# Performance work log

Hardware: AMD Instinct MI355X
Metric: run time of the kernel (lower is better)

Reference implementation:

```python
import jax
import jax.numpy as jnp
from jax import lax

D_MODEL = 1024
BATCH = 2
SEQ = 8192
DEPTH = 2
DEC_BATCH = 32
DEC_SEQ = 16
PAST_LEN = 4096

CHUNK = 64
N_EVEN = (DEPTH + 1) // 2
N_ODD = DEPTH // 2
HEAD_DIM = 64
N_Q_HEADS = 8
N_KV_HEADS = 2
Q_GROUP = N_Q_HEADS // N_KV_HEADS
WINDOW = 128
WIN_CHUNKS = -(-WINDOW // CHUNK)
SWA_ROWS = WIN_CHUNKS * CHUNK
BAND = (WIN_CHUNKS + 1) * CHUNK
ROPE_THETA = 10000.0
NEG = -1e30
D_LRU = 512
LRU_BLOCKS = 8
LRU_BW = D_LRU // LRU_BLOCKS
CONV_W = 4
LRU_C = 8.0
Q_W = N_Q_HEADS * HEAD_DIM
KV_W = N_KV_HEADS * HEAD_DIM
EVEN_IN = Q_W + 2 * KV_W + 2 * D_LRU
EVEN_MIX = Q_W + D_LRU
CHUNK_MLP = 128
D_C = D_MODEL
C_GROUPS = 8
C_GW = D_C // C_GROUPS
D_FF = 4 * D_MODEL
EPS = 1e-6


def rms_norm(x, g):
    xf = x.astype(jnp.float32)
    y = xf * lax.rsqrt(jnp.mean(xf * xf, axis=-1, keepdims=True) + EPS)
    return (y * g.astype(jnp.float32)).astype(x.dtype)


def layer_norm(x, g):
    xf = x.astype(jnp.float32)
    xc = xf - jnp.mean(xf, axis=-1, keepdims=True)
    y = xc * lax.rsqrt(jnp.mean(xc * xc, axis=-1, keepdims=True) + EPS)
    return (y * g.astype(jnp.float32)).astype(x.dtype)


def rope(x, pos):
    half = HEAD_DIM // 2
    inv = ROPE_THETA ** (-jnp.arange(half, dtype=jnp.float32) / half)
    ang = pos.astype(jnp.float32)[:, None] * inv[None, :]
    cos = jnp.cos(ang)[None, :, None, :]
    sin = jnp.sin(ang)[None, :, None, :]
    xf = x.astype(jnp.float32)
    x1, x2 = xf[..., :half], xf[..., half:]
    return jnp.concatenate([x1 * cos - x2 * sin, x2 * cos + x1 * sin], axis=-1).astype(x.dtype)


def softmax_with_sink(s, sink):
    sk = sink.astype(jnp.float32)[:, :, None, None]
    m = jnp.maximum(jnp.max(s, axis=-1, keepdims=True), sk)
    e = jnp.exp(s - m)
    return e / (jnp.sum(e, axis=-1, keepdims=True) + jnp.exp(sk - m))


def swa_banded(q, k, v, sinks):
    bsz, s_len = q.shape[:2]
    nc = s_len // CHUNK
    pad = WIN_CHUNKS * CHUNK
    kp = jnp.pad(k, ((0, 0), (pad, 0), (0, 0), (0, 0)))
    vp = jnp.pad(v, ((0, 0), (pad, 0), (0, 0), (0, 0)))

    def band(t):
        return jnp.concatenate(
            [t[:, j * CHUNK:j * CHUNK + s_len].reshape(bsz, nc, CHUNK, N_KV_HEADS, HEAD_DIM)
             for j in range(WIN_CHUNKS + 1)], axis=2)

    kb, vb = band(kp), band(vp)
    qb = q.reshape(bsz, nc, CHUNK, N_KV_HEADS, Q_GROUP, HEAD_DIM)
    s = jnp.einsum('bcqkgd,bcskd->bckgqs', qb, kb, preferred_element_type=jnp.float32) * (HEAD_DIM ** -0.5)
    key_chunk = jnp.arange(nc)[:, None] - WIN_CHUNKS + jnp.arange(BAND)[None, :] // CHUNK
    s = jnp.where((key_chunk >= 0)[None, :, None, None, None, :], s, NEG)
    p = softmax_with_sink(s, sinks.reshape(N_KV_HEADS, Q_GROUP))
    o = jnp.einsum('bckgqs,bcskd->bcqkgd', p.astype(v.dtype), vb)
    return o.reshape(bsz, s_len, Q_W)


def swa_step(q, kk, vv, sinks):
    bsz, t = q.shape[:2]
    qg = q.reshape(bsz, t, N_KV_HEADS, Q_GROUP, HEAD_DIM)
    s = jnp.einsum('btkgd,bskd->bkgts', qg, kk, preferred_element_type=jnp.float32) * (HEAD_DIM ** -0.5)
    p = softmax_with_sink(s, sinks.reshape(N_KV_HEADS, Q_GROUP))
    o = jnp.einsum('bkgts,bskd->btkgd', p.astype(vv.dtype), vv)
    return o.reshape(bsz, t, Q_W)


def causal_conv(xr, buf, w, b):
    t = xr.shape[1]
    xp = jnp.concatenate([buf.astype(xr.dtype), xr], axis=1)
    y = xp[:, 0:t] * w[0] + b
    for i in range(1, CONV_W):
        y = y + xp[:, i:i + t] * w[i]
    return y, xp[:, -(CONV_W - 1):]


def rg_lru(xc, h0, wa, ba, wx, bx, lam):
    bsz, t, _ = xc.shape
    xb = xc.reshape(bsz, t, LRU_BLOCKS, LRU_BW)
    r = jax.nn.sigmoid(jnp.einsum('btnc,ncd->btnd', xb, wa).reshape(bsz, t, D_LRU) + ba)
    gi = jax.nn.sigmoid(jnp.einsum('btnc,ncd->btnd', xb, wx).reshape(bsz, t, D_LRU) + bx)
    log_a = -LRU_C * r.astype(jnp.float32) * jax.nn.softplus(-lam.astype(jnp.float32))
    a = jnp.exp(log_a)
    bterm = jnp.sqrt(-jnp.expm1(2.0 * log_a)) * (gi * xc).astype(jnp.float32)
    bterm = bterm.at[:, 0].add(a[:, 0] * h0.astype(jnp.float32))

    def combine(lhs, rhs):
        a1, b1 = lhs
        a2, b2 = rhs
        return a1 * a2, a2 * b1 + b2

    _, h = lax.associative_scan(combine, (a, bterm), axis=1)
    return h.astype(xc.dtype), h[:, -1].astype(h0.dtype)


def even_mixer(x, pos, k_cache, v_cache, h0, conv_buf, w_in, q_g, k_g, sinks,
               conv_w, conv_b, wa, ba, wx, bx, lam, w_out):
    bsz, t, _ = x.shape
    h = x @ w_in
    o1 = Q_W
    o2 = o1 + KV_W
    o3 = o2 + KV_W
    o4 = o3 + D_LRU
    q = h[..., :o1].reshape(bsz, t, N_Q_HEADS, HEAD_DIM)
    k = h[..., o1:o2].reshape(bsz, t, N_KV_HEADS, HEAD_DIM)
    v = h[..., o2:o3].reshape(bsz, t, N_KV_HEADS, HEAD_DIM)
    xr = h[..., o3:o4]
    gr = h[..., o4:]
    q = rope(rms_norm(q, q_g), pos)
    k = rope(rms_norm(k, k_g), pos)
    if k_cache is None:
        att = swa_banded(q, k, v, sinks)
        new_k, new_v = k[:, -SWA_ROWS:], v[:, -SWA_ROWS:]
        h0 = jnp.zeros((bsz, D_LRU), x.dtype)
        conv_buf = jnp.zeros((bsz, CONV_W - 1, D_LRU), x.dtype)
    else:
        rows = k_cache.shape[1]
        kk = jnp.concatenate([k_cache.astype(k.dtype), k], axis=1)
        vv = jnp.concatenate([v_cache.astype(v.dtype), v], axis=1)
        att = swa_step(q, kk, vv, sinks)
        new_k, new_v = kk[:, -rows:], vv[:, -rows:]
    xc, new_buf = causal_conv(xr, conv_buf, conv_w, conv_b)
    hs, new_h = rg_lru(xc, h0, wa, ba, wx, bx, lam)
    rec = hs * jax.nn.gelu(gr)
    out = jnp.concatenate([att, rec], axis=-1) @ w_out
    return out, new_k, new_v, new_h, new_buf


def gmlp_mixer(x, w_in, v_g, ws, bs, w_out):
    bsz, t, _ = x.shape
    z = jax.nn.gelu(x @ w_in)
    u = z[..., :D_C]
    v = layer_norm(z[..., D_C:], v_g)
    rows = min(t, CHUNK_MLP)
    nc = t // rows
    mask = jnp.tril(jnp.ones((rows, rows), dtype=bool))
    w = jnp.where(mask[None], ws[:, :rows, :rows], 0.0)
    vb = v.reshape(bsz, nc, rows, C_GROUPS, C_GW)
    sv = jnp.einsum('gts,bcsgw->bctgw', w.astype(v.dtype), vb) + bs[:, :rows].T[None, None, :, :, None]
    out = (u * sv.reshape(bsz, t, D_C)) @ w_out
    return out, v


def channel_mlp(x, w1, w2):
    return jnp.square(jax.nn.relu(x @ w1)) @ w2


def setup_inputs(seed: int = 0) -> dict:
    key = jax.random.key(seed)
    ks = iter(jax.random.split(key, 40))

    def nrm(shape, scale):
        return scale * jax.random.normal(next(ks), shape, jnp.float32)

    e, o = N_EVEN, N_ODD
    u = jax.random.uniform(next(ks), (e, D_LRU), jnp.float32, 0.9, 0.999)
    sg = u ** (1.0 / LRU_C)
    lam = jnp.log(sg) - jnp.log1p(-sg)
    return {
        'x_prompt': nrm((BATCH, SEQ, D_MODEL), 1.0),
        'x_sample': nrm((DEC_BATCH, DEC_SEQ, D_MODEL), 1.0),
        'cache_swa_k': nrm((e, DEC_BATCH, SWA_ROWS, N_KV_HEADS, HEAD_DIM), 1.0),
        'cache_swa_v': nrm((e, DEC_BATCH, SWA_ROWS, N_KV_HEADS, HEAD_DIM), 1.0),
        'state_lru_h': nrm((e, DEC_BATCH, D_LRU), 0.5),
        'state_lru_conv': nrm((e, DEC_BATCH, CONV_W - 1, D_LRU), 1.0),
        'e_norm_g': 1.0 + nrm((e, D_MODEL), 0.02),
        'e_w_in': nrm((e, D_MODEL, EVEN_IN), D_MODEL ** -0.5),
        'e_q_norm_g': 1.0 + nrm((e, HEAD_DIM), 0.02),
        'e_k_norm_g': 1.0 + nrm((e, HEAD_DIM), 0.02),
        'e_sinks': nrm((e, N_Q_HEADS), 0.5),
        'e_conv_w': nrm((e, CONV_W, D_LRU), CONV_W ** -0.5),
        'e_conv_b': nrm((e, D_LRU), 0.02),
        'e_gate_a_w': nrm((e, LRU_BLOCKS, LRU_BW, LRU_BW), LRU_BW ** -0.5),
        'e_gate_a_b': nrm((e, D_LRU), 0.02),
        'e_gate_x_w': nrm((e, LRU_BLOCKS, LRU_BW, LRU_BW), LRU_BW ** -0.5),
        'e_gate_x_b': nrm((e, D_LRU), 0.02),
        'e_lru_lambda': lam,
        'e_w_out': nrm((e, EVEN_MIX, D_MODEL), EVEN_MIX ** -0.5),
        'o_norm_g': 1.0 + nrm((o, D_MODEL), 0.02),
        'o_w_in': nrm((o, D_MODEL, 2 * D_C), D_MODEL ** -0.5),
        'o_v_norm_g': 1.0 + nrm((o, D_C), 0.02),
        'o_spatial_w': nrm((o, C_GROUPS, CHUNK_MLP, CHUNK_MLP), CHUNK_MLP ** -0.5),
        'o_spatial_b': 1.0 + nrm((o, C_GROUPS, CHUNK_MLP), 0.02),
        'o_w_out': nrm((o, D_C, D_MODEL), D_C ** -0.5),
        'ffn_norm_g': 1.0 + nrm((DEPTH, D_MODEL), 0.02),
        'ffn_w1': nrm((DEPTH, D_MODEL, D_FF), D_MODEL ** -0.5),
        'ffn_w2': nrm((DEPTH, D_FF, D_MODEL), D_FF ** -0.5),
    }


def reference(x_prompt, x_sample, cache_swa_k, cache_swa_v, state_lru_h, state_lru_conv,
              e_norm_g, e_w_in, e_q_norm_g, e_k_norm_g, e_sinks, e_conv_w, e_conv_b,
              e_gate_a_w, e_gate_a_b, e_gate_x_w, e_gate_x_b, e_lru_lambda, e_w_out,
              o_norm_g, o_w_in, o_v_norm_g, o_spatial_w, o_spatial_b, o_w_out,
              ffn_norm_g, ffn_w1, ffn_w2):
    pos_p = jnp.arange(x_prompt.shape[1])
    pos_s = PAST_LEN + jnp.arange(x_sample.shape[1])
    yp, ys = x_prompt, x_sample
    kp_l, vp_l, hp_l, cp_l = [], [], [], []
    ks_l, vs_l, hs_l, cs_l = [], [], [], []
    gv_l = []
    for layer in range(DEPTH):
        if layer % 2 == 0:
            e = layer // 2
            ew = (e_w_in[e], e_q_norm_g[e], e_k_norm_g[e], e_sinks[e], e_conv_w[e], e_conv_b[e],
                  e_gate_a_w[e], e_gate_a_b[e], e_gate_x_w[e], e_gate_x_b[e], e_lru_lambda[e], e_w_out[e])
            mp, kpn, vpn, hpn, cpn = even_mixer(rms_norm(yp, e_norm_g[e]), pos_p, None, None, None, None, *ew)
            ms, ksn, vsn, hsn, csn = even_mixer(rms_norm(ys, e_norm_g[e]), pos_s, cache_swa_k[e], cache_swa_v[e],
                                                state_lru_h[e], state_lru_conv[e], *ew)
            kp_l.append(kpn)
            vp_l.append(vpn)
            hp_l.append(hpn)
            cp_l.append(cpn)
            ks_l.append(ksn)
            vs_l.append(vsn)
            hs_l.append(hsn)
            cs_l.append(csn)
        else:
            o = layer // 2
            ow = (o_w_in[o], o_v_norm_g[o], o_spatial_w[o], o_spatial_b[o], o_w_out[o])
            mp, _ = gmlp_mixer(rms_norm(yp, o_norm_g[o]), *ow)
            ms, vsn = gmlp_mixer(rms_norm(ys, o_norm_g[o]), *ow)
            gv_l.append(vsn)
        yp = yp + mp
        ys = ys + ms
        yp = yp + channel_mlp(rms_norm(yp, ffn_norm_g[layer]), ffn_w1[layer], ffn_w2[layer])
        ys = ys + channel_mlp(rms_norm(ys, ffn_norm_g[layer]), ffn_w1[layer], ffn_w2[layer])
    return (yp, ys,
            jnp.stack(kp_l), jnp.stack(vp_l), jnp.stack(hp_l), jnp.stack(cp_l),
            jnp.stack(ks_l), jnp.stack(vs_l), jnp.stack(hs_l), jnp.stack(cs_l),
            jnp.stack(gv_l))
```

## Files before the change

### kernel.hip

```cpp
#include <hip/hip_runtime.h>
#include <cstdio>
#include <cstdint>
#include <cmath>

#define LAS __attribute__((address_space(3)))
#define GAS __attribute__((address_space(1)))
typedef unsigned short bf16_t;
typedef short bf16x8 __attribute__((ext_vector_type(8)));
typedef short s16x4 __attribute__((ext_vector_type(4)));
typedef float f32x4 __attribute__((ext_vector_type(4)));
typedef float f32x2 __attribute__((ext_vector_type(2)));
typedef float f32x16 __attribute__((ext_vector_type(16)));
typedef unsigned u32x4 __attribute__((ext_vector_type(4)));
typedef unsigned u32x2 __attribute__((ext_vector_type(2)));
typedef __bf16 bf16x2_t __attribute__((ext_vector_type(2)));

constexpr int D = 1024, SEQ = 8192, NB = 2, MP = NB * SEQ, DB = 32, DS = 16, MS = DB * DS, M = MP + MS;
constexpr int EIN = 1792, FF = 4096, DL = 512, PAST = 4096;
constexpr int C_K = 512, C_V = 640, C_XR = 768, C_GR = 1280;
constexpr float EPS = 1e-6f;
constexpr float SCQ = 0.125f * 1.4426950408889634f;
constexpr float LOG2E = 1.4426950408889634f;

constexpr size_t MiB = 1u << 20;
// ... 487 lines not shown
        const int row = idx >> 3, ch = idx & 7;
        u32x4 kq = {0u, 0u, 0u, 0u}, vq = {0u, 0u, 0u, 0u};
        if (!SAMPLE) {
            const int t = (c - 2) * 64 + row;
            if (t >= 0) { const bf16_t* p = H1 + (size_t)(b * SEQ + t) * EIN + 64 * kh + 8 * ch; kq = *(const u32x4*)(p + C_K); vq = *(const u32x4*)(p + C_V); }
        } else {
            if (row < 128) { const size_t o = ((size_t)(b * 128 + row) * 2 + kh) * 64 + 8 * ch;
                const f32x4 k0 = *(const f32x4*)(a.in[2] + o), k1 = *(const f32x4*)(a.in[2] + o + 4), v0 = *(const f32x4*)(a.in[3] + o), v1 = *(const f32x4*)(a.in[3] + o + 4);
                kq = (u32x4){cvtpk(k0[0], k0[1]), cvtpk(k0[2], k0[3]), cvtpk(k1[0], k1[1]), cvtpk(k1[2], k1[3])};
                vq = (u32x4){cvtpk(v0[0], v0[1]), cvtpk(v0[2], v0[3]), cvtpk(v1[0], v1[1]), cvtpk(v1[2], v1[3])}; }
            else if (row < 144) { const bf16_t* p = H1 + (size_t)(MP + b * DS + (row - 128)) * EIN + 64 * kh + 8 * ch; kq = *(const u32x4*)(p + C_K); vq = *(const u32x4*)(p + C_V); }
        }
        *(LAS u32x4*)(lds + AT_KS + row * 128 + ((ch ^ (row & 7)) << 4)) = kq;
        LAS bf16_t* vt = (LAS bf16_t*)(lds + AT_VT) + row;
        const unsigned vw[4] = {vq.x, vq.y, vq.z, vq.w};
#pragma unroll
        for (int i = 0; i < 4; ++i) { vt[(8 * ch + 2 * i) * (AT_VTS / 2)] = (bf16_t)(vw[i] & 0xffffu); vt[(8 * ch + 2 * i + 1) * (AT_VTS / 2)] = (bf16_t)(vw[i] >> 16); }
    }
    __syncthreads();
    if (!SAMPLE || wave < 2) {
        const int ql = lane & 31, hi = lane >> 5;
        int qrow, head;
        if (!SAMPLE) { head = 4 * kh + (wave >> 1); qrow = b * SEQ + c * 64 + 32 * (wave & 1) + ql; }
        else { const int idx = 32 * wave + ql; head = 4 * kh + (idx >> 4); qrow = MP + b * DS + (idx & 15); }
        bf16x8 qf[4];
#pragma unroll
        for (int s = 0; s < 4; ++s) qf[s] = *(const bf16x8*)(H1 + (size_t)qrow * EIN + head * 64 + 16 * s + 8 * hi);
        const float sinkl = a.in[10][head] * LOG2E;
        f32x16 S[NKT];
        const int kt0 = SAMPLE ? 0 : (c >= 2 ? 0 : (2 - c) * 2);
#pragma unroll
        for (int kt = 0; kt < NKT; ++kt) {
            f32x16 acc = {};
#pragma unroll
            for (int s = 0; s < 4; ++s) {
                const bf16x8 kf = *(const LAS bf16x8*)(lds + AT_KS + (32 * kt + ql) * 128 + (((2 * s + hi) ^ (ql & 7)) << 4));
                acc = __builtin_amdgcn_mfma_f32_32x32x16_bf16(kf, qf[s], acc, 0, 0, 0);
            }
            if (!SAMPLE) { if (kt < kt0) {
#pragma unroll
                for (int r = 0; r < 16; ++r) acc[r] = -1e30f; } }
            else if (kt == NKT - 1) {
#pragma unroll
                for (int r = 8; r < 16; ++r) acc[r] = -1e30f; }
            S[kt] = acc;
        }
        float mx = sinkl;
#pragma unroll
        for (int kt = 0; kt < NKT; ++kt)
#pragma unroll
            for (int r = 0; r < 16; ++r) mx = fmaxf(mx, S[kt][r]);
        mx = fmaxf(mx, __shfl_xor(mx, 32));
        float ls = 0.f;
#pragma unroll
        for (int kt = 0; kt < NKT; ++kt)
#pragma unroll
            for (int r = 0; r < 16; ++r) { const float p = __builtin_amdgcn_exp2f(S[kt][r] - mx); S[kt][r] = p; ls += p; }
        ls += __shfl_xor(ls, 32);
        ls += __builtin_amdgcn_exp2f(sinkl - mx);
        const float inv = 1.0f / ls;
        f32x16 o[2] = {};
#pragma unroll
        for (int kt = 0; kt < NKT; ++kt)
#pragma unroll
            for (int s = 0; s < 2; ++s) {
                u32x4 pw; pw.x = cvtpk(S[kt][8 * s], S[kt][8 * s + 1]); pw.y = cvtpk(S[kt][8 * s + 2], S[kt][8 * s + 3]); pw.z = cvtpk(S[kt][8 * s + 4], S[kt][8 * s + 5]); pw.w = cvtpk(S[kt][8 * s + 6], S[kt][8 * s + 7]);
                const bf16x8 pf = __builtin_bit_cast(bf16x8, pw);
#pragma unroll
                for (int dt = 0; dt < 2; ++dt) {
                    const LAS unsigned char* vp = lds + AT_VT + (32 * dt + ql) * AT_VTS + (32 * kt + 16 * s + 4 * hi) * 2;
                    const u32x2 v0 = *(const LAS u32x2*)vp, v1 = *(const LAS u32x2*)(vp + 16);
                    const u32x4 vw = {v0.x, v0.y, v1.x, v1.y};
                    o[dt] = __builtin_amdgcn_mfma_f32_32x32x16_bf16(__builtin_bit_cast(bf16x8, vw), pf, o[dt], 0, 0, 0);
                }
            }
        bf16_t* orow = (bf16_t*)(a.ws + WS_AO) + (size_t)qrow * D + head * 64 + 4 * hi;
#pragma unroll
        for (int dt = 0; dt < 2; ++dt)
#pragma unroll
            for (int gq = 0; gq < 4; ++gq) {
                const u32x2 w = {cvtpk(o[dt][4 * gq] * inv, o[dt][4 * gq + 1] * inv), cvtpk(o[dt][4 * gq + 2] * inv, o[dt][4 * gq + 3] * inv)};
                *(u32x2*)(orow + 32 * dt + 8 * gq) = w;
            }
    }
    __syncthreads();
}

constexpr int LR_XC = 0;
constexpr int LR_XF = 16384;
constexpr int LR_A = 49152;
constexpr int LR_B = 81920;
constexpr int LR_SEG = 114688;
constexpr int LR_CAR = 118784;
template <bool APPLY, bool SAMPLE>
__device__ __forceinline__ void lru_unit(const Args& a, LAS unsigned char* lds, int b, int blk, int cg, int tid, int lane, int wave) {
    const bf16_t* H1 = (const bf16_t*)(a.ws + WS_H1);
    const int ch0 = 128 * cg;
    const size_t row0 = SAMPLE ? (size_t)(MP + b * DS) : (size_t)b * SEQ + (size_t)blk * 256;
    LAS float* XF = (LAS float*)(lds + LR_XF); LAS float* LA = (LAS float*)(lds + LR_A); LAS float* LB = (LAS float*)(lds + LR_B);
    LAS f32x2* SEG = (LAS f32x2*)(lds + LR_SEG); LAS float* CAR = (LAS float*)(lds + LR_CAR);
    const int ct = wave & 3, tt = wave >> 2, ql = lane & 31, hi = lane >> 5;
    const int nblk = 2 * cg + (ct >> 1), dofs = 32 * (ct & 1);
    bf16x8 wf[2][4];
#pragma unroll
    for (int gte = 0; gte < 2; ++gte)
#pragma unroll
        for (int s = 0; s < 4; ++s) wf[gte][s] = *(const bf16x8*)((const bf16_t*)(a.ws + WS_GATE) + (size_t)(gte * 8 + nblk) * 4096 + (dofs + ql) * 64 + 16 * s + 8 * hi);
    const int chw = ch0 + 32 * ct + ql;
    const float ba = a.in[14][chw], bx = a.in[16][chw], sp8 = ((const float*)(a.ws + WS_SP8))[chw];
    const int sch = tid & 127, seg = tid >> 7;
    float Aun = 1.f, Hun = 0.f;
    if (APPLY) {
        if (tid < 128) {
            float h;
            if (SAMPLE) h = a.in[4][b * DL + ch0 + tid];
            else { h = 0.f; const f32x2* cp = (const f32x2*)(a.ws + WS_CARRY) + (size_t)b * 32 * DL + ch0 + tid;
#pragma unroll 8
                for (int j = 0; j < 32; ++j) { const int jj = j < blk ? j : 0; const f32x2 ah = cp[(size_t)jj * DL]; const float A_ = j < blk ? ah.x : 1.f, H_ = j < blk ? ah.y : 0.f; h = A_ * h + H_; } }
            CAR[tid] = h;
        }
    }
    constexpr int NSUB = SAMPLE ? 1 : 4;
    for (int sc = 0; sc < NSUB; ++sc) {
        const int t0 = 64 * sc;
        for (int idx = tid; idx < 64 * 16; idx += NTHR) {
            const int tok = idx >> 4, c8 = idx & 15, ch = ch0 + 8 * c8;
            float xc[8];
            { const f32x4 b0 = *(const f32x4*)(a.in[12] + ch), b1 = *(const f32x4*)(a.in[12] + ch + 4);
              xc[0] = b0[0]; xc[1] = b0[1]; xc[2] = b0[2]; xc[3] = b0[3]; xc[4] = b1[0]; xc[5] = b1[1]; xc[6] = b1[2]; xc[7] = b1[3]; }
            const bool live = !SAMPLE || tok < DS;
#pragma unroll
            for (int i = 0; i < 4; ++i) {
                const int tl = t0 + tok - 3 + i;
                float xv[8];
                bool have = live;
                if (SAMPLE) {
                    if (tl < 0) { const float* p = a.in[5] + (size_t)(b * 3 + (3 + tl)) * DL + ch; const f32x4 p0 = *(const f32x4*)p, p1 = *(const f32x4*)(p + 4);
                        xv[0] = p0[0]; xv[1] = p0[1]; xv[2] = p0[2]; xv[3] = p0[3]; xv[4] = p1[0]; xv[5] = p1[1]; xv[6] = p1[2]; xv[7] = p1[3]; }
                    else { const u32x4 w = *(const u32x4*)(H1 + (row0 + (live ? tl : 0)) * EIN + C_XR + ch);
                        xv[0] = bflo(w.x); xv[1] = bfhi(w.x); xv[2] = bflo(w.y); xv[3] = bfhi(w.y); xv[4] = bflo(w.z); xv[5] = bfhi(w.z); xv[6] = bflo(w.w); xv[7] = bfhi(w.w); }
                } else {
                    const long tg = (long)blk * 256 + tl;
                    have = tg >= 0;
                    const u32x4 w = *(const u32x4*)(H1 + ((size_t)b * SEQ + (size_t)(have ? tg : 0)) * EIN + C_XR + ch);
                    xv[0] = bflo(w.x); xv[1] = bfhi(w.x); xv[2] = bflo(w.y); xv[3] = bfhi(w.y); xv[4] = bflo(w.z); xv[5] = bfhi(w.z); xv[6] = bflo(w.w); xv[7] = bfhi(w.w);
                }
                const f32x4 w0 = *(const f32x4*)(a.in[11] + i * DL + ch), w1 = *(const f32x4*)(a.in[11] + i * DL + ch + 4);
                const float wv[8] = {w0[0], w0[1], w0[2], w0[3], w1[0], w1[1], w1[2], w1[3]};
#pragma unroll
                for (int e = 0; e < 8; ++e) xc[e] += have ? xv[e] * wv[e] : 0.f;
            }
            if (!live) {
#pragma unroll
                for (int e = 0; e < 8; ++e) xc[e] = 0.f; }
            *(LAS f32x4*)(XF + tok * 128 + 8 * c8) = (f32x4){xc[0], xc[1], xc[2], xc[3]}; *(LAS f32x4*)(XF + tok * 128 + 8 * c8 + 4) = (f32x4){xc[4], xc[5], xc[6], xc[7]};
            *(LAS u32x4*)(lds + LR_XC + tok * 256 + ((c8 ^ (tok & 15)) << 4)) = (u32x4){cvtpk(xc[0], xc[1]), cvtpk(xc[2], xc[3]), cvtpk(xc[4], xc[5]), cvtpk(xc[6], xc[7])};
        }
        __syncthreads();
        {
            f32x16 ga = {}, gx = {};
#pragma unroll
            for (int s = 0; s < 4; ++s) {
                const int tok = 32 * tt + ql, c8 = 8 * (ct >> 1) + 2 * s + hi;
                const bf16x8 xa = *(const LAS bf16x8*)(lds + LR_XC + tok * 256 + ((c8 ^ (tok & 15)) << 4));
                ga = __builtin_amdgcn_mfma_f32_32x32x16_bf16(xa, wf[0][s], ga, 0, 0, 0);
                gx = __builtin_amdgcn_mfma_f32_32x32x16_bf16(xa, wf[1][s], gx, 0, 0, 0);
            }
#pragma unroll
            for (int r = 0; r < 16; ++r) {
                const int tok = 32 * tt + crow(r, hi), cl = 32 * ct + ql;
                const float rg = sigmoid_f(ga[r] + ba), ig = sigmoid_f(gx[r] + bx);
                const float la = -rg * sp8;
                const float av = __expf(la);
                const float bt = sqrtf(-expm1f(2.0f * la)) * (ig * XF[tok * 128 + cl]);
                LA[tok * 128 + cl] = av; LB[tok * 128 + cl] = bt;
            }
        }
        __syncthreads();
        if (!SAMPLE || seg == 0) {
            float P = 1.f, Hh = 0.f;
#pragma unroll
            for (int i = 0; i < 16; ++i) { const float av = LA[(16 * seg + i) * 128 + sch], bv = LB[(16 * seg + i) * 128 + sch]; Hh = av * Hh + bv; P *= av; }
            SEG[seg * 128 + sch] = (f32x2){P, Hh};
        }
        __syncthreads();
        if (!APPLY) {
            if (seg == 0) {
                float Ps = 1.f, Hs = 0.f;
#pragma unroll
                for (int s = 0; s < 4; ++s) { const f32x2 ph = SEG[s * 128 + sch]; Hs = ph.x * Hs + ph.y; Ps *= ph.x; }
                Hun = Ps * Hun + Hs; Aun *= Ps;
            }
        } else {
            if (!SAMPLE || seg == 0) {
                float h = CAR[sch];
#pragma unroll
                for (int s = 0; s < 3; ++s) if (s < seg) { const f32x2 ph = SEG[s * 128 + sch]; h = ph.x * h + ph.y; }
                const size_t rbase = row0 + (size_t)(SAMPLE ? 0 : t0) + 16 * seg;
                const bf16_t* gp = H1 + rbase * EIN + C_GR + ch0 + sch;
                bf16_t* op = (bf16_t*)(a.ws + WS_AO) + rbase * D + 512 + ch0 + sch;
#pragma unroll
                for (int i = 0; i < 16; ++i) {
                    const float av = LA[(16 * seg + i) * 128 + sch], bv = LB[(16 * seg + i) * 128 + sch];
                    h = av * h + bv;
                    const float gg = __uint_as_float((unsigned)gp[(size_t)i * EIN] << 16);
                    op[(size_t)i * D] = (bf16_t)(cvtpk(h * gg, 0.f) & 0xffffu);
                }
                if (SAMPLE) a.out[pg8::EpiIn::O_HS + (size_t)b * DL + ch0 + sch] = h;
                else if (seg == 3) { Hun = h; }
            }
            __syncthreads();
            if (!SAMPLE && seg == 3) CAR[sch] = Hun;
        }
        __syncthreads();
    }
    if (!APPLY) { if (seg == 0) ((f32x2*)(a.ws + WS_CARRY))[((size_t)b * 32 + blk) * DL + ch0 + sch] = (f32x2){Aun, Hun}; }
    else if (!SAMPLE && blk == 31 && seg == 3) a.out[pg8::EpiIn::O_HP + (size_t)b * DL + ch0 + sch] = Hun;
}

constexpr int GT_W = 0;
constexpr int GT_V = 32768;
constexpr int GT_ST = 65536;
constexpr int GT_VF = 66560;
__device__ __forceinline__ f32x2 ln_stats(const f32x2* lnp, int r) {
    const f32x4* p = (const f32x4*)(lnp + (size_t)r * 16); float s1 = 0.f, s2 = 0.f;
#pragma unroll
    for (int i = 0; i < 8; ++i) { const f32x4 v = p[i]; s1 += v[0] + v[2]; s2 += v[1] + v[3]; }
    const float mean = s1 * (1.0f / D), var = s2 * (1.0f / D) - mean * mean;
    return (f32x2){mean, __builtin_amdgcn_rsqf(fmaxf(var, 0.f) + EPS)};
}
__device__ __forceinline__ void gate_load_w(const Args& a, LAS unsigned char* lds, int g, int tid) {
    const bf16_t* W = (const bf16_t*)(a.ws + WS_SPW) + (size_t)g * 16384;
    for (int idx = tid; idx < 128 * 16; idx += NTHR) { const int t = idx >> 4, ch = idx & 15; *(LAS u32x4*)(lds + GT_W + t * 256 + ((ch ^ (t & 15)) << 4)) = *(const u32x4*)(W + t * 128 + 8 * ch); }
}
__device__ __forceinline__ void gate_unit(const Args& a, LAS unsigned char* lds, int j, int g, int tid, int lane, int wave) {
    const bf16_t* Z = (const bf16_t*)(a.ws + WS_Z);
    const f32x2* lnp = (const f32x2*)(a.ws + WS_LNP);
    LAS f32x2* ST = (LAS f32x2*)(lds + GT_ST);
    const size_t row0 = (size_t)j * 128;
    if (tid < 128) ST[tid] = ln_stats(lnp, (int)row0 + tid);
    __syncthreads();
    for (int idx = tid; idx < 128 * 16; idx += NTHR) {
        const int s = idx >> 4, cw = idx & 15;
        const u32x4 w = *(const u32x4*)(Z + (row0 + s) * 2048 + 1024 + g * 128 + 8 * cw);
        const f32x4 g0 = *(const f32x4*)(a.in[21] + g * 128 + 8 * cw), g1 = *(const f32x4*)(a.in[21] + g * 128 + 8 * cw + 4);
        const f32x2 st = ST[s];
        const float v[8] = {(bflo(w.x) - st.x) * st.y * g0[0], (bfhi(w.x) - st.x) * st.y * g0[1], (bflo(w.y) - st.x) * st.y * g0[2], (bfhi(w.y) - st.x) * st.y * g0[3],
                            (bflo(w.z) - st.x) * st.y * g1[0], (bfhi(w.z) - st.x) * st.y * g1[1], (bflo(w.w) - st.x) * st.y * g1[2], (bfhi(w.w) - st.x) * st.y * g1[3]};
#pragma unroll
        for (int i = 0; i < 8; ++i) { const int wv = 8 * cw + i; *(LAS bf16_t*)(lds + GT_V + wv * 256 + (((s >> 3) ^ (wv & 15)) << 4) + (s & 7) * 2) = (bf16_t)(cvtpk(v[i], 0.f) & 0xffffu); }
    }
    __syncthreads();
    const int wi = wave & 3, ql = lane & 31, hi = lane >> 5;
    const bf16_t* U = Z;
    bf16_t* O = (bf16_t*)(a.ws + WS_AO2);
#pragma unroll
    for (int q = 0; q < 2; ++q) {
        const int tj = (wave < 4) ? (q == 0 ? 0 : 3) : (q == 0 ? 1 : 2);
        f32x16 acc = {};
        for (int st = 0; st < 2 * (tj + 1); ++st) {
            const int wv = 32 * wi + ql, t = 32 * tj + ql, chk = 2 * st + hi;
            const bf16x8 af = *(const LAS bf16x8*)(lds + GT_V + wv * 256 + ((chk ^ (wv & 15)) << 4));
            const bf16x8 bf = *(const LAS bf16x8*)(lds + GT_W + t * 256 + ((chk ^ (t & 15)) << 4));
            acc = __builtin_amdgcn_mfma_f32_32x32x16_bf16(af, bf, acc, 0, 0, 0);
        }
        const int t = 32 * tj + ql; const float bs = a.in[23][g * 128 + t];
        const size_t r = row0 + t;
#pragma unroll
        for (int gq = 0; gq < 4; ++gq) {
            const int wv = 32 * wi + 8 * gq + 4 * hi;
            const u32x2 uw = *(const u32x2*)(U + r * 2048 + g * 128 + wv);
            const u32x2 ow = {cvtpk(bflo(uw.x) * (acc[4 * gq] + bs), bfhi(uw.x) * (acc[4 * gq + 1] + bs)), cvtpk(bflo(uw.y) * (acc[4 * gq + 2] + bs), bfhi(uw.y) * (acc[4 * gq + 3] + bs))};
            *(u32x2*)(O + r * D + g * 128 + wv) = ow;
        }
    }
    __syncthreads();
}
__device__ __forceinline__ void gate_unit_sample(const Args& a, LAS unsigned char* lds, int b, int g, int tid) {
    const bf16_t* Z = (const bf16_t*)(a.ws + WS_Z);
    const f32x2* lnp = (const f32x2*)(a.ws + WS_LNP);
    LAS float* VF = (LAS float*)(lds + GT_VF);
    const int t = tid >> 5, c4 = (tid & 31) * 4; const size_t r = (size_t)MP + b * DS + t;
    {
        const f32x2 st = ln_stats(lnp, (int)r);
        const u32x2 w = *(const u32x2*)(Z + r * 2048 + 1024 + g * 128 + c4);
        const f32x4 gv = *(const f32x4*)(a.in[21] + g * 128 + c4);
        const f32x4 v = {(bflo(w.x) - st.x) * st.y * gv[0], (bfhi(w.x) - st.x) * st.y * gv[1], (bflo(w.y) - st.x) * st.y * gv[2], (bfhi(w.y) - st.x) * st.y * gv[3]};
        *(LAS f32x4*)(VF + t * 128 + c4) = v;
        *(f32x4*)(a.out + pg8::EpiIn::O_GV + ((size_t)b * DS + t) * D + g * 128 + c4) = v;
    }
    __syncthreads();
    {
        const float bs = a.in[23][g * 128 + t];
        f32x4 sv = {bs, bs, bs, bs};
        const float* wrow = a.in[22] + ((size_t)g * 128 + t) * 128;
        for (int s = 0; s <= t; ++s) { const float w = wrow[s]; sv += w * *(const LAS f32x4*)(VF + s * 128 + c4); }
        const u32x2 uw = *(const u32x2*)(Z + r * 2048 + g * 128 + c4);
        const u32x2 ow = {cvtpk(bflo(uw.x) * sv[0], bfhi(uw.x) * sv[1]), cvtpk(bflo(uw.y) * sv[2], bfhi(uw.y) * sv[3])};
        *(u32x2*)((bf16_t*)(a.ws + WS_AO2) + r * D + g * 128 + c4) = ow;
    }
    __syncthreads();
}

__global__ void __launch_bounds__(NTHR, 2) mk_fwd(Args args) {
    extern __shared__ __attribute__((aligned(16))) unsigned char lds_raw[];
    LAS unsigned char* lds = (LAS unsigned char*)lds_raw;
    volatile LAS unsigned* MISC = (volatile LAS unsigned*)(lds + MISC_OFF);
    const int tid = threadIdx.x, lane = tid & 63, wave = __builtin_amdgcn_readfirstlane(tid >> 6);
    const int G = gridDim.x; const int bx = blockIdx.x; const int vcu = (G % 8 == 0) ? (bx % 8) * (G / 8) + bx / 8 : bx;
    gu32* ctl = (gu32*)(args.ws + WS_CTL);
    for (int u = tid; u < (LDS_BYTES - LDSCTL_OFF) / 4; u += NTHR) ((LAS unsigned*)(lds + LDSCTL_OFF))[u] = 0u;
    __syncthreads();
    XcdBarrier bar; bar.bar = (unsigned*)(ctl + CW_BAR) + args.li * XCD_BAR_WORDS; bar.x = 0; bar.st = nullptr;
    if (N_LAUNCHES != PER_PHASE) bar = xcd_barrier_post((unsigned*)(ctl + CW_BAR) + args.li * XCD_BAR_WORDS, MISC + 8);
#define GRID_BAR() do { if (N_LAUNCHES != PER_PHASE) xcd_barrier(bar); } while (0)
    const int lo = args.ph_lo, hi_ = args.ph_hi;
#define IN(k) (lo <= (k) && (k) < hi_)
#define BOTH(k) (IN(k) && IN((k) + 1))
    unsigned char* ws = args.ws;
    bf16_t* YA = (bf16_t*)(ws + WS_YA); bf16_t* YB = (bf16_t*)(ws + WS_YB); bf16_t* HID = (bf16_t*)(ws + WS_BIG);
    float* SSQ = (float*)(ws + WS_SSQ);

    if (IN(0)) { p0_prologue(args, lds, vcu, G, tid, lane, wave); if (BOTH(0)) GRID_BAR(); }

    if (IN(1)) {
        pg8::Gemm g{(const bf16_t*)(ws + WS_XB), (const bf16_t*)(ws + WS_WIN_E), M, EIN, D}; pg8::StaticOrder S; S.init(M, EIN, G, bx);
        pg8::EpiIn E{(bf16_t*)(ws + WS_H1), (const float*)(ws + WS_RS0), (const f32x4*)(ws + WS_ROPE), args.in[8], args.in[9], args.out};
        pg8::gemm_phase<pg8::EpiIn, pg8::StaticOrder, true, true>(lds + RING_OFF, g, S, E);
        if (BOTH(1)) GRID_BAR();
    }
    if (IN(2)) {
        for (int u = vcu; u < 256; u += G) lru_unit<false, false>(args, lds, u >> 7, (u >> 2) & 31, u & 3, tid, lane, wave);
        __syncthreads();
        for (int u = vcu; u < 512; u += G) attn_unit<false>(args, lds, u >> 8, (u >> 1) & 127, u & 1, tid, lane, wave);
        for (int u = vcu; u < 64; u += G) attn_unit<true>(args, lds, u >> 1, 0, u & 1, tid, lane, wave);
        for (int u = vcu - 64; u >= 0 && u < 128; u += G) lru_unit<true, true>(args, lds, u >> 2, 0, u & 3, tid, lane, wave);
        if (BOTH(2)) GRID_BAR();
    }
    if (IN(3)) {
        for (int u = vcu; u < 256; u += G) lru_unit<true, false>(args, lds, u >> 7, (u >> 2) & 31, u & 3, tid, lane, wave);
        if (BOTH(3)) GRID_BAR();
    }
    if (IN(4)) {
        pg8::Gemm g{(const bf16_t*)(ws + WS_AO), (const bf16_t*)(ws + WS_WOUT_E), M, D, D}; pg8::StaticOrder S; S.init(M, D, G, bx);
        pg8::EpiRes<true> E{args.in[0], args.in[1], nullptr, YA, SSQ};
        pg8::gemm_phase<pg8::EpiRes<true>, pg8::StaticOrder, true, true>(lds + RING_OFF, g, S, E);
        if (BOTH(4)) GRID_BAR();
    }
    if (IN(5)) {
        pg8::Gemm g{YA, (const bf16_t*)(ws + WS_W1A), M, FF, D}; pg8::StaticOrder S; S.init(M, FF, G, bx);
        pg8::EpiAct<0> E{SSQ, HID, FF, nullptr};
        pg8::gemm_phase<pg8::EpiAct<0>, pg8::StaticOrder, true, true>(lds + RING_OFF, g, S, E);
        if (BOTH(5)) GRID_BAR();
    }
    if (IN(6)) {
        pg8::Gemm g{HID, (const bf16_t*)(ws + WS_W2A), M, D, FF}; pg8::StaticOrder S; S.init(M, D, G, bx);
        pg8::EpiRes<false> E{nullptr, nullptr, YA, YB, SSQ};
        pg8::gemm_phase<pg8::EpiRes<false>, pg8::StaticOrder, true, true>(lds + RING_OFF, g, S, E);
        if (BOTH(6)) GRID_BAR();
    }
    if (IN(7)) {
        pg8::Gemm g{YB, (const bf16_t*)(ws + WS_WIN_O), M, 2 * D, D}; pg8::StaticOrder S; S.init(M, 2 * D, G, bx);
        pg8::EpiAct<1> E{SSQ, (bf16_t*)(ws + WS_Z), 2 * D, (f32x2*)(ws + WS_LNP)};
        pg8::gemm_phase<pg8::EpiAct<1>, pg8::StaticOrder, true, true>(lds + RING_OFF, g, S, E);
        if (BOTH(7)) GRID_BAR();
    }
    if (IN(8)) {
        const int g = vcu & 7;
        gate_load_w(args, lds, g, tid);
        __syncthreads();
        for (int j = vcu >> 3; j < 128; j += G / 8) gate_unit(args, lds, j, g, tid, lane, wave);
        for (int u = vcu; u < 256; u += G) gate_unit_sample(args, lds, u >> 3, u & 7, tid);
        if (BOTH(8)) GRID_BAR();
    }
    if (IN(9)) {
        pg8::Gemm g{(const bf16_t*)(ws + WS_AO2), (const bf16_t*)(ws + WS_WOUT_O), M, D, D}; pg8::StaticOrder S; S.init(M, D, G, bx);
        pg8::EpiRes<false> E{nullptr, nullptr, YB, YA, SSQ};
        pg8::gemm_phase<pg8::EpiRes<false>, pg8::StaticOrder, true, true>(lds + RING_OFF, g, S, E);
        if (BOTH(9)) GRID_BAR();
    }
    if (IN(10)) {
        pg8::Gemm g{YA, (const bf16_t*)(ws + WS_W1B), M, FF, D}; pg8::StaticOrder S; S.init(M, FF, G, bx);
        pg8::EpiAct<0> E{SSQ, HID, FF, nullptr};
        pg8::gemm_phase<pg8::EpiAct<0>, pg8::StaticOrder, true, true>(lds + RING_OFF, g, S, E);
        if (BOTH(10)) GRID_BAR();
    }
    if (IN(11)) {
        pg8::Gemm g{HID, (const bf16_t*)(ws + WS_W2B), M, D, FF}; pg8::StaticOrder S; S.init(M, D, G, bx);
        pg8::EpiOut E{YA, args.out};
        pg8::gemm_phase<pg8::EpiOut, pg8::StaticOrder, true, true>(lds + RING_OFF, g, S, E);
    }
#undef IN
#undef BOTH
#undef GRID_BAR
}

extern "C" void kernel_launch(void* const* d_in, const int* in_sizes, int n_in, void* d_out, int out_size, void* d_ws, size_t ws_size, hipStream_t stream) {
    static int grid = 0;
    if (grid == 0) {
        if (n_in != 28 || ws_size < WS_END) { fprintf(stderr, "kernel_launch: expected 28 inputs and >= %zu bytes of workspace; got %d, %zu\n", (size_t)WS_END, n_in, ws_size); grid = -1; return; }
        int dev = 0, cus = 0, per_cu = 0;
        if (hipGetDevice(&dev) != hipSuccess || hipDeviceGetAttribute(&cus, hipDeviceAttributeMultiprocessorCount, dev) != hipSuccess) { grid = -1; return; }
        if (hipFuncSetAttribute((const void*)mk_fwd, hipFuncAttributeMaxDynamicSharedMemorySize, LDS_BYTES) != hipSuccess) { fprintf(stderr, "kernel_launch: hipFuncSetAttribute failed\n"); grid = -1; return; }
        if (hipOccupancyMaxActiveBlocksPerMultiprocessor(&per_cu, (const void*)mk_fwd, NTHR, LDS_BYTES) != hipSuccess || per_cu < 1) fprintf(stderr, "kernel_launch: occupancy query reports %d\n", per_cu);
        (void)hipGetLastError();
        grid = cus;
        if (grid > 256) grid = 256;
        grid &= ~7;
    }
    if (grid <= 0) return;
    (void)hipMemsetAsync((char*)d_ws + WS_CTL, 0, CTL_ZERO_BYTES, stream);
    Args a{};
    for (int i = 0; i < 28; ++i) a.in[i] = (const float*)d_in[i];
    a.out = (float*)d_out; a.ws = (unsigned char*)d_ws;
    if (N_LAUNCHES == 1) { a.ph_lo = 0; a.ph_hi = PER_PHASE; a.li = 0; hipLaunchKernelGGL(mk_fwd, dim3(grid), dim3(NTHR), LDS_BYTES, stream, a); }
    else { for (int li = 0; li < PER_PHASE; ++li) { a.ph_lo = li; a.ph_hi = li + 1; a.li = 0; hipLaunchKernelGGL(mk_fwd, dim3(grid), dim3(NTHR), LDS_BYTES, stream, a); } }
}
```

Baseline: 1.194 ms.

## Split sample rows into separate small-tile GEMM path with split-K tiles

Each GEMM phase now runs the large persistent GEMM over only the prompt rows and handles the 512 sample rows with a separate small-tile GEMM. That GEMM uses 32/64-row tiles, split-K across waves and an LDS reduction, and carries its own epilogues for rope/QK-norm, residual, activation and output. The aim is to cut tile-quantization waste and load imbalance from the sample rows padding out large tiles. In the first GEMM the tail tiles are steered to otherwise idle blocks. The cost is duplicated epilogue logic and extra per-tile synchronization in the small path.

```diff
diff --git a/kernel.hip b/kernel.hip
--- a/kernel.hip
+++ b/kernel.hip
@@ -813,6 +813,151 @@
     __syncthreads();
 }
 
+
+namespace sg {
+constexpr int P_OFF = 98304, RS_OFF = RING_BYTES + 1024;
+template <int BMS, int BNS> struct Cfg { static constexpr int NT = (BMS / 32) * (BNS / 32), NKG = 8 / NT, KS = 8 / NKG, NCH = (BMS + BNS) * 16 / NTHR, BUF = (BMS + BNS) * 256; };
+template <int BMS, int BNS>
+__device__ __forceinline__ void load_c(LAS unsigned char* lds, int row, int c8, float (&v)[8]) {
+    using C = Cfg<BMS, BNS>;
+    const int tt = (row >> 5) * (BNS / 32) + (c8 >> 2);
+    const LAS float* p = (const LAS float*)(lds + P_OFF + tt * 4096) + (row & 31) * 32 + (c8 & 3) * 8;
+    f32x4 a = *(const LAS f32x4*)p, b = *(const LAS f32x4*)(p + 4);
+#pragma unroll
+    for (int kg = 1; kg < C::NKG; ++kg) { a += *(const LAS f32x4*)(p + kg * C::NT * 1024); b += *(const LAS f32x4*)(p + kg * C::NT * 1024 + 4); }
+    v[0] = a[0]; v[1] = a[1]; v[2] = a[2]; v[3] = a[3]; v[4] = b[0]; v[5] = b[1]; v[6] = b[2]; v[7] = b[3];
+}
+__device__ __forceinline__ u32x4 pack8(const float (&o)[8]) { return (u32x4){cvtpk(o[0], o[1]), cvtpk(o[2], o[3]), cvtpk(o[4], o[5]), cvtpk(o[6], o[7])}; }
+__device__ __forceinline__ void unpack8(const u32x4 w, float (&o)[8]) { o[0] = bflo(w.x); o[1] = bfhi(w.x); o[2] = bflo(w.y); o[3] = bfhi(w.y); o[4] = bflo(w.z); o[5] = bfhi(w.z); o[6] = bflo(w.w); o[7] = bfhi(w.w); }
+
+struct SIn {
+    bf16_t* H1; const float* rs0; const f32x4* rope; const float* qg; const float* kg; float* out;
+    __device__ __forceinline__ void prep(LAS unsigned char*, int, int) const {}
+    __device__ __forceinline__ void item(LAS unsigned char* lds, int tm, int tn, int row, int c8, const float (&v)[8]) const {
+        const int rr = tm * 64 + row, r = MP + rr, b = rr >> 4, t = rr & 15; const float rs = rs0[r];
+        const int kind = tn < 8 ? 0 : (tn < 10 ? 1 : (tn < 12 ? 2 : (tn < 20 ? 3 : 4)));
+        float o[8];
+        if (kind <= 1) {
+            float ss = 0.f;
+#pragma unroll
+            for (int e = 0; e < 8; ++e) { const float x = v[e] * rs; ss += x * x; }
+            ss += __shfl_xor(ss, 1); ss += __shfl_xor(ss, 2); ss += __shfl_xor(ss, 4);
+            const float sc = rs * __builtin_amdgcn_rsqf(ss * (1.0f / 64.0f) + EPS);
+            float pv[8]; load_c<64, 64>(lds, row, c8 ^ 4, pv);
+            const float* g = kind == 0 ? qg : kg; const int d0 = 8 * c8, dp = 8 * (c8 ^ 4);
+            const f32x4* cs = rope + (size_t)(PAST + t) * 16 + (d0 & 31) / 2;
+            const f32x4 g0 = *(const f32x4*)(g + d0), g1 = *(const f32x4*)(g + d0 + 4), h0 = *(const f32x4*)(g + dp), h1 = *(const f32x4*)(g + dp + 4);
+            const float go[8] = {g0[0], g0[1], g0[2], g0[3], g1[0], g1[1], g1[2], g1[3]}, gp[8] = {h0[0], h0[1], h0[2], h0[3], h1[0], h1[1], h1[2], h1[3]};
+            const float sgn = c8 < 4 ? -1.f : 1.f;
+#pragma unroll
+            for (int q = 0; q < 4; ++q) { const f32x4 c = cs[q];
+                { const float xo = v[2 * q] * sc * go[2 * q], xp = pv[2 * q] * sc * gp[2 * q]; o[2 * q] = xo * c[0] + sgn * xp * c[1]; }
+                { const float xo = v[2 * q + 1] * sc * go[2 * q + 1], xp = pv[2 * q + 1] * sc * gp[2 * q + 1]; o[2 * q + 1] = xo * c[2] + sgn * xp * c[3]; } }
+        } else if (kind == 4) {
+#pragma unroll
+            for (int e = 0; e < 8; ++e) o[e] = gelu_t(v[e] * rs);
+        } else {
+#pragma unroll
+            for (int e = 0; e < 8; ++e) o[e] = v[e] * rs;
+        }
+        float ob[8]; const float qs = kind == 0 ? SCQ : 1.0f;
+#pragma unroll
+        for (int e = 0; e < 8; ++e) ob[e] = o[e] * qs;
+        *(u32x4*)(H1 + (size_t)r * EIN + 64 * tn + 8 * c8) = pack8(ob);
+        float* dst = nullptr;
+        if (kind == 1 || kind == 2) dst = out + (kind == 1 ? pg8::EpiIn::O_KS : pg8::EpiIn::O_VS) + ((size_t)(b * 128 + 112 + t) * 2 + (tn & 1)) * 64 + 8 * c8;
+        else if (kind == 3 && t >= DS - 3) dst = out + pg8::EpiIn::O_CS + (size_t)(b * 3 + (t - (DS - 3))) * 512 + (tn - 12) * 64 + 8 * c8;
+        if (dst) { *(f32x4*)dst = (f32x4){o[0], o[1], o[2], o[3]}; *(f32x4*)(dst + 4) = (f32x4){o[4], o[5], o[6], o[7]}; }
+    }
+};
+template <bool RES_F32> struct SRes {
+    const float* xs; const bf16_t* rb; bf16_t* Y; float* ssq;
+    __device__ __forceinline__ void prep(LAS unsigned char*, int, int) const {}
+    __device__ __forceinline__ void item(LAS unsigned char*, int tm, int tn, int row, int c8, const float (&v)[8]) const {
+        const int rr = tm * 32 + row, r = MP + rr, col = 64 * tn + 8 * c8; float res[8];
+        if (RES_F32) { const f32x4 a = *(const f32x4*)(xs + (size_t)rr * D + col), b = *(const f32x4*)(xs + (size_t)rr * D + col + 4); res[0] = a[0]; res[1] = a[1]; res[2] = a[2]; res[3] = a[3]; res[4] = b[0]; res[5] = b[1]; res[6] = b[2]; res[7] = b[3]; }
+        else unpack8(*(const u32x4*)(rb + (size_t)r * D + col), res);
+        float y[8], s = 0.f;
+#pragma unroll
+        for (int e = 0; e < 8; ++e) { y[e] = res[e] + v[e]; s += y[e] * y[e]; }
+        s += __shfl_xor(s, 1); s += __shfl_xor(s, 2); s += __shfl_xor(s, 4);
+        if (c8 == 0) ssq[(size_t)r * 16 + tn] = s;
+        *(u32x4*)(Y + (size_t)r * D + col) = pack8(y);
+    }
+};
+template <int ACT, int BMS, int BNS> struct SAct {
+    const float* ssq; bf16_t* O; int ldc; f32x2* lnp;
+    __device__ __forceinline__ void prep(LAS unsigned char* lds, int tm, int tid) const { if (tid < BMS) ((LAS float*)(lds + RS_OFF))[tid] = pg8::row_rs(ssq, MP + tm * BMS + tid); }
+    __device__ __forceinline__ void item(LAS unsigned char* lds, int tm, int tn, int row, int c8, const float (&v)[8]) const {
+        const int r = MP + tm * BMS + row, col = BNS * tn + 8 * c8; const float rs = ((const LAS float*)(lds + RS_OFF))[row];
+        float o[8], s1 = 0.f, s2 = 0.f;
+#pragma unroll
+        for (int e = 0; e < 8; ++e) { const float x = v[e] * rs; if (ACT == 0) { const float a = fmaxf(x, 0.f); o[e] = a * a; } else { o[e] = gelu_t(x); s1 += o[e]; s2 += o[e] * o[e]; } }
+        *(u32x4*)(O + (size_t)r * ldc + col) = pack8(o);
+        if (ACT == 1) { s1 += __shfl_xor(s1, 1); s1 += __shfl_xor(s1, 2); s1 += __shfl_xor(s1, 4); s2 += __shfl_xor(s2, 1); s2 += __shfl_xor(s2, 2); s2 += __shfl_xor(s2, 4);
+            if ((c8 & 7) == 0 && col >= 1024) lnp[(size_t)r * 16 + (col >> 6) - 16] = (f32x2){s1, s2}; }
+    }
+};
+struct SOut {
+    const bf16_t* rb; float* out;
+    __device__ __forceinline__ void prep(LAS unsigned char*, int, int) const {}
+    __device__ __forceinline__ void item(LAS unsigned char*, int tm, int tn, int row, int c8, const float (&v)[8]) const {
+        const int r = MP + tm * 32 + row, col = 64 * tn + 8 * c8; float res[8]; unpack8(*(const u32x4*)(rb + (size_t)r * D + col), res);
+        float* dst = out + (size_t)r * D + col;
+        *(f32x4*)dst = (f32x4){res[0] + v[0], res[1] + v[1], res[2] + v[2], res[3] + v[3]}; *(f32x4*)(dst + 4) = (f32x4){res[4] + v[4], res[5] + v[5], res[6] + v[6], res[7] + v[7]};
+    }
+};
+
+template <int BMS, int BNS, class Epi>
+__device__ __forceinline__ void small_gemm(LAS unsigned char* lds, const bf16_t* A, const bf16_t* Bt, int N, int K, int t_first, int t_stride, const Epi& E, int tid, int lane, int wave) {
+    using C = Cfg<BMS, BNS>;
+    constexpr int NTM = MS / BMS; const int ntiles = NTM * (N / BNS), nk = K / 128;
+    const int ql = lane & 31, hi = lane >> 5;
+    const int tt = wave % C::NT, kg = wave / C::NT, mt = tt / (BNS / 32), nt = tt % (BNS / 32);
+    for (int tile = t_first; tile < ntiles; tile += t_stride) {
+        const int tm = tile % NTM, tn = tile / NTM;
+        E.prep(lds, tm, tid);
+        const bf16_t* srcp[C::NCH]; unsigned dst[C::NCH];
+#pragma unroll
+        for (int i = 0; i < C::NCH; ++i) { const int q = tid + NTHR * i, row = q >> 4, pos = q & 15;
+            srcp[i] = (row < BMS ? A + (size_t)(MP + tm * BMS + row) * K : Bt + (size_t)(tn * BNS + row - BMS) * K) + pos * 8;
+            dst[i] = (unsigned)(row * 256 + ((pos ^ (row & 15)) << 4)); }
+        u32x4 stg[C::NCH];
+#pragma unroll
+        for (int i = 0; i < C::NCH; ++i) stg[i] = *(const u32x4*)(srcp[i]);
+#pragma unroll
+        for (int i = 0; i < C::NCH; ++i) *(LAS u32x4*)(lds + dst[i]) = stg[i];
+        __syncthreads();
+        f32x16 acc = {};
+        for (int ks = 0; ks < nk; ++ks) {
+            const bool more = ks + 1 < nk;
+            if (more) {
+#pragma unroll
+                for (int i = 0; i < C::NCH; ++i) stg[i] = *(const u32x4*)(srcp[i] + (size_t)(ks + 1) * 128); }
+            const LAS unsigned char* base = lds + (ks & 1) * C::BUF;
+#pragma unroll
+            for (int s = 0; s < C::KS; ++s) {
+                const int sk = kg * C::KS + s, arow = 32 * mt + ql, brow = BMS + 32 * nt + ql;
+                const bf16x8 af = *(const LAS bf16x8*)(base + arow * 256 + (((2 * sk + hi) ^ (ql & 15)) << 4));
+                const bf16x8 bf = *(const LAS bf16x8*)(base + brow * 256 + (((2 * sk + hi) ^ (ql & 15)) << 4));
+                acc = __builtin_amdgcn_mfma_f32_32x32x16_bf16(af, bf, acc, 0, 0, 0);
+            }
+            if (more) {
+#pragma unroll
+                for (int i = 0; i < C::NCH; ++i) *(LAS u32x4*)(lds + ((ks + 1) & 1) * C::BUF + dst[i]) = stg[i]; }
+            __syncthreads();
+        }
+        { LAS float* P = (LAS float*)(lds + P_OFF + wave * 4096);
+#pragma unroll
+          for (int r = 0; r < 16; ++r) P[crow(r, hi) * 32 + ql] = acc[r]; }
+        __syncthreads();
+        constexpr int NIT = BMS * BNS / 8, CPR = BNS / 8;
+        for (int q = tid; q < NIT; q += NTHR) { const int row = q / CPR, c8 = q % CPR; float v[8]; load_c<BMS, BNS>(lds, row, c8, v); E.item(lds, tm, tn, row, c8, v); }
+        __syncthreads();
+    }
+}
+}
+
 __global__ void __launch_bounds__(NTHR, 2) mk_fwd(Args args) {
     extern __shared__ __attribute__((aligned(16))) unsigned char lds_raw[];
     LAS unsigned char* lds = (LAS unsigned char*)lds_raw;
@@ -835,9 +980,11 @@
     if (IN(0)) { p0_prologue(args, lds, vcu, G, tid, lane, wave); if (BOTH(0)) GRID_BAR(); }
 
     if (IN(1)) {
-        pg8::Gemm g{(const bf16_t*)(ws + WS_XB), (const bf16_t*)(ws + WS_WIN_E), M, EIN, D}; pg8::StaticOrder S; S.init(M, EIN, G, bx);
+        pg8::Gemm g{(const bf16_t*)(ws + WS_XB), (const bf16_t*)(ws + WS_WIN_E), MP, EIN, D}; pg8::StaticOrder S; S.init(MP, EIN, G, bx);
         pg8::EpiIn E{(bf16_t*)(ws + WS_H1), (const float*)(ws + WS_RS0), (const f32x4*)(ws + WS_ROPE), args.in[8], args.in[9], args.out};
         pg8::gemm_phase<pg8::EpiIn, pg8::StaticOrder, true, true>(lds + RING_OFF, g, S, E);
+        { sg::SIn SE{(bf16_t*)(ws + WS_H1), (const float*)(ws + WS_RS0), (const f32x4*)(ws + WS_ROPE), args.in[8], args.in[9], args.out};
+          const bool idle = (G == 256); sg::small_gemm<64, 64>(lds, (const bf16_t*)(ws + WS_XB), (const bf16_t*)(ws + WS_WIN_E), EIN, D, idle ? (bx >= 192 ? bx - 192 : 1 << 20) : vcu, idle ? 64 : G, SE, tid, lane, wave); }
         if (BOTH(1)) GRID_BAR();
     }
     if (IN(2)) {
@@ -853,27 +1000,31 @@
         if (BOTH(3)) GRID_BAR();
     }
     if (IN(4)) {
-        pg8::Gemm g{(const bf16_t*)(ws + WS_AO), (const bf16_t*)(ws + WS_WOUT_E), M, D, D}; pg8::StaticOrder S; S.init(M, D, G, bx);
+        pg8::Gemm g{(const bf16_t*)(ws + WS_AO), (const bf16_t*)(ws + WS_WOUT_E), MP, D, D}; pg8::StaticOrder S; S.init(MP, D, G, bx);
         pg8::EpiRes<true> E{args.in[0], args.in[1], nullptr, YA, SSQ};
         pg8::gemm_phase<pg8::EpiRes<true>, pg8::StaticOrder, true, true>(lds + RING_OFF, g, S, E);
+        { sg::SRes<true> SE{args.in[1], nullptr, YA, SSQ}; sg::small_gemm<32, 64>(lds, (const bf16_t*)(ws + WS_AO), (const bf16_t*)(ws + WS_WOUT_E), D, D, vcu, G, SE, tid, lane, wave); }
         if (BOTH(4)) GRID_BAR();
     }
     if (IN(5)) {
-        pg8::Gemm g{YA, (const bf16_t*)(ws + WS_W1A), M, FF, D}; pg8::StaticOrder S; S.init(M, FF, G, bx);
+        pg8::Gemm g{YA, (const bf16_t*)(ws + WS_W1A), MP, FF, D}; pg8::StaticOrder S; S.init(MP, FF, G, bx);
         pg8::EpiAct<0> E{SSQ, HID, FF, nullptr};
         pg8::gemm_phase<pg8::EpiAct<0>, pg8::StaticOrder, true, true>(lds + RING_OFF, g, S, E);
+        { sg::SAct<0, 64, 128> SE{SSQ, HID, FF, nullptr}; sg::small_gemm<64, 128>(lds, YA, (const bf16_t*)(ws + WS_W1A), FF, D, vcu, G, SE, tid, lane, wave); }
         if (BOTH(5)) GRID_BAR();
     }
     if (IN(6)) {
-        pg8::Gemm g{HID, (const bf16_t*)(ws + WS_W2A), M, D, FF}; pg8::StaticOrder S; S.init(M, D, G, bx);
+        pg8::Gemm g{HID, (const bf16_t*)(ws + WS_W2A), MP, D, FF}; pg8::StaticOrder S; S.init(MP, D, G, bx);
         pg8::EpiRes<false> E{nullptr, nullptr, YA, YB, SSQ};
         pg8::gemm_phase<pg8::EpiRes<false>, pg8::StaticOrder, true, true>(lds + RING_OFF, g, S, E);
+        { sg::SRes<false> SE{nullptr, YA, YB, SSQ}; sg::small_gemm<32, 64>(lds, HID, (const bf16_t*)(ws + WS_W2A), D, FF, vcu, G, SE, tid, lane, wave); }
         if (BOTH(6)) GRID_BAR();
     }
     if (IN(7)) {
-        pg8::Gemm g{YB, (const bf16_t*)(ws + WS_WIN_O), M, 2 * D, D}; pg8::StaticOrder S; S.init(M, 2 * D, G, bx);
+        pg8::Gemm g{YB, (const bf16_t*)(ws + WS_WIN_O), MP, 2 * D, D}; pg8::StaticOrder S; S.init(MP, 2 * D, G, bx);
         pg8::EpiAct<1> E{SSQ, (bf16_t*)(ws + WS_Z), 2 * D, (f32x2*)(ws + WS_LNP)};
         pg8::gemm_phase<pg8::EpiAct<1>, pg8::StaticOrder, true, true>(lds + RING_OFF, g, S, E);
+        { sg::SAct<1, 64, 64> SE{SSQ, (bf16_t*)(ws + WS_Z), 2 * D, (f32x2*)(ws + WS_LNP)}; sg::small_gemm<64, 64>(lds, YB, (const bf16_t*)(ws + WS_WIN_O), 2 * D, D, vcu, G, SE, tid, lane, wave); }
         if (BOTH(7)) GRID_BAR();
     }
     if (IN(8)) {
@@ -885,21 +1036,24 @@
         if (BOTH(8)) GRID_BAR();
     }
     if (IN(9)) {
-        pg8::Gemm g{(const bf16_t*)(ws + WS_AO2), (const bf16_t*)(ws + WS_WOUT_O), M, D, D}; pg8::StaticOrder S; S.init(M, D, G, bx);
+        pg8::Gemm g{(const bf16_t*)(ws + WS_AO2), (const bf16_t*)(ws + WS_WOUT_O), MP, D, D}; pg8::StaticOrder S; S.init(MP, D, G, bx);
         pg8::EpiRes<false> E{nullptr, nullptr, YB, YA, SSQ};
         pg8::gemm_phase<pg8::EpiRes<false>, pg8::StaticOrder, true, true>(lds + RING_OFF, g, S, E);
+        { sg::SRes<false> SE{nullptr, YB, YA, SSQ}; sg::small_gemm<32, 64>(lds, (const bf16_t*)(ws + WS_AO2), (const bf16_t*)(ws + WS_WOUT_O), D, D, vcu, G, SE, tid, lane, wave); }
         if (BOTH(9)) GRID_BAR();
     }
     if (IN(10)) {
-        pg8::Gemm g{YA, (const bf16_t*)(ws + WS_W1B), M, FF, D}; pg8::StaticOrder S; S.init(M, FF, G, bx);
+        pg8::Gemm g{YA, (const bf16_t*)(ws + WS_W1B), MP, FF, D}; pg8::StaticOrder S; S.init(MP, FF, G, bx);
         pg8::EpiAct<0> E{SSQ, HID, FF, nullptr};
         pg8::gemm_phase<pg8::EpiAct<0>, pg8::StaticOrder, true, true>(lds + RING_OFF, g, S, E);
+        { sg::SAct<0, 64, 128> SE{SSQ, HID, FF, nullptr}; sg::small_gemm<64, 128>(lds, YA, (const bf16_t*)(ws + WS_W1B), FF, D, vcu, G, SE, tid, lane, wave); }
         if (BOTH(10)) GRID_BAR();
     }
     if (IN(11)) {
-        pg8::Gemm g{HID, (const bf16_t*)(ws + WS_W2B), M, D, FF}; pg8::StaticOrder S; S.init(M, D, G, bx);
+        pg8::Gemm g{HID, (const bf16_t*)(ws + WS_W2B), MP, D, FF}; pg8::StaticOrder S; S.init(MP, D, G, bx);
         pg8::EpiOut E{YA, args.out};
         pg8::gemm_phase<pg8::EpiOut, pg8::StaticOrder, true, true>(lds + RING_OFF, g, S, E);
+        { sg::SOut SE{YA, args.out}; sg::small_gemm<32, 64>(lds, HID, (const bf16_t*)(ws + WS_W2B), D, FF, vcu, G, SE, tid, lane, wave); }
     }
 #undef IN
 #undef BOTH
```

Result: faster. 1.055 ms (-11.7%).
